# Kernel tuning notes

Hardware: AMD Instinct MI355X
Metric: run time of the kernel (lower is better)

Reference implementation:

```python
"""Hybrid decoder layer with parallel head groups (Hymba-style integration).

One layer: RMSNorm -> a single combined input projection whose columns are split between
(A) a gated DeltaNet head group (short causal conv on q/k/v, per-head decay, chunked delta rule)
and (B) a forgetting-attention (FoX) head group (softmax attention plus a cumulative log-forget-gate
bias, swept in 128-query blocks). Both groups read the same normalised input. Their outputs are
concatenated over heads into a single output projection and added to the residual. This is followed
by RMSNorm -> SwiGLU FFN -> residual add, then a sigmoid-gated per-layer input embedding added to the
residual, and a final RMSNorm.

Inputs:  x (BATCH, SEQ, D_MODEL) float32, p (DEPTH, BATCH, SEQ, 256) float32, plus weights.
Output:  (BATCH, SEQ, D_MODEL)
"""
import jax, jax.numpy as jnp
from jax import lax
import numpy as np

D_MODEL = 1024
BATCH = 8
SEQ = 2048
DEPTH = 1

PLE_DIM = 256
MIX_WIDTH = D_MODEL
GDN_WIDTH = D_MODEL // 2
GDN_HEAD_DIM = 128
GDN_HEADS = GDN_WIDTH // GDN_HEAD_DIM
FOX_WIDTH = MIX_WIDTH - GDN_WIDTH
FOX_HEAD_DIM = 64
FOX_HEADS = FOX_WIDTH // FOX_HEAD_DIM
CONV_WIDTH = 4
CHUNK = 64
Q_BLOCK = 128
D_FF = -(-8 * D_MODEL // (3 * 256)) * 256
EPS = 1e-6

IN_SIZES = [3 * GDN_WIDTH, GDN_WIDTH, GDN_HEADS, GDN_HEADS, 3 * FOX_WIDTH, FOX_HEADS]
D_IN = sum(IN_SIZES)
IN_SPLITS = [sum(IN_SIZES[:i + 1]) for i in range(len(IN_SIZES) - 1)]


def rmsnorm(x, w):
    xf = x.astype(jnp.float32)
    y = xf * lax.rsqrt(jnp.mean(xf * xf, axis=-1, keepdims=True) + EPS)
    return (y * w.astype(jnp.float32)).astype(x.dtype)


def l2norm(x):
    return x * lax.rsqrt(jnp.sum(x * x, axis=-1, keepdims=True) + EPS)


def causal_depthwise_conv(x, w):
    c = x.shape[-1]
    return lax.conv_general_dilated(
        x, w.astype(x.dtype)[:, None, :], window_strides=(1,),
        padding=[(CONV_WIDTH - 1, 0)], dimension_numbers=('NWC', 'WIO', 'NWC'),
        feature_group_count=c)


def gated_delta_rule(q, k, v, g, beta):
    '''Chunked gated delta rule. q,k (B,S,H,dk), v (B,S,H,dv), g log-decay (B,S,H), beta (B,S,H).
    S_t = exp(g_t) (I - beta_t k_t k_t^T) S_{t-1} + beta_t k_t v_t^T ;  o_t = S_t^T q_t.'''
    b, s, h, dk = q.shape
    dv = v.shape[-1]
    n = s // CHUNK

    def chunk(t):
        return jnp.moveaxis(t.reshape((b, n, CHUNK, h) + t.shape[3:]), 3, 2)

    q = chunk(q * (dk ** -0.5))
    k, v, g, beta = chunk(k), chunk(v), chunk(g), chunk(beta)
    gc = jnp.cumsum(g, axis=-1)
    lower = jnp.tril(jnp.ones((CHUNK, CHUNK), bool))
    strict = jnp.tril(jnp.ones((CHUNK, CHUNK), bool), -1)
    diff = gc[..., :, None] - gc[..., None, :]
    decay = jnp.where(lower, jnp.exp(jnp.where(lower, diff, 0.0)), 0.0)
    kb = k * beta[..., None]
    vb = v * beta[..., None]
    kk = jnp.einsum('bnhid,bnhjd->bnhij', kb, k) * decay
    a_mat = jnp.where(strict, kk, 0.0) + jnp.eye(CHUNK, dtype=kk.dtype)
    rhs = jnp.concatenate([vb, kb * jnp.exp(gc)[..., None]], axis=-1)
    sol = lax.linalg.triangular_solve(a_mat, rhs, left_side=True, lower=True, unit_diagonal=True)
    u, w = sol[..., :dv], sol[..., dv:]
    qk = jnp.where(lower, jnp.einsum('bnhid,bnhjd->bnhij', q, k) * decay, 0.0)

    def step(state, xs):
        q_c, k_c, u_c, w_c, gc_c, qk_c = xs
        v_new = u_c - jnp.einsum('bhcd,bhde->bhce', w_c, state)
        o = (jnp.einsum('bhcd,bhde->bhce', q_c * jnp.exp(gc_c)[..., None], state)
             + jnp.einsum('bhij,bhje->bhie', qk_c, v_new))
        g_last = gc_c[..., -1]
        k_dec = k_c * jnp.exp(g_last[..., None] - gc_c)[..., None]
        state = state * jnp.exp(g_last)[..., None, None] + jnp.einsum('bhcd,bhce->bhde', k_dec, v_new)
        return state, o

    xs = tuple(jnp.moveaxis(t, 1, 0) for t in (q, k, u, w, gc, qk))
    state0 = jnp.zeros((b, h, dk, dv), jnp.float32)
    _, o = lax.scan(step, state0, xs)
    o = jnp.moveaxis(jnp.moveaxis(o, 0, 1), 2, 3)
    return o.reshape(b, s, h, dv)


def forgetting_attention(q, k, v, log_f):
    '''FoX: softmax(q.k/sqrt(d) + c_t - c_s) over s<=t, c = cumsum(log f). q,k,v (B,S,H,d), log_f (B,S,H).'''
    b, s, h, d = q.shape
    scale = d ** -0.5
    c = jnp.cumsum(log_f.astype(jnp.float32), axis=1).transpose(0, 2, 1)
    q, k, v = (t.transpose(0, 2, 1, 3) for t in (q, k, v))
    outs = []
    for blk in range(s // Q_BLOCK):
        q0, q1 = blk * Q_BLOCK, (blk + 1) * Q_BLOCK
        logits = jnp.einsum('bhqd,bhkd->bhqk', q[:, :, q0:q1], k[:, :, :q1],
                            preferred_element_type=jnp.float32) * scale
        logits = logits + c[:, :, q0:q1, None] - c[:, :, None, :q1]
        causal = jnp.arange(q0, q1)[:, None] >= jnp.arange(q1)[None, :]
        logits = jnp.where(causal, logits, -jnp.inf)
        prob = jax.nn.softmax(logits, axis=-1)
        outs.append(jnp.einsum('bhqk,bhkd->bhqd', prob.astype(v.dtype), v[:, :, :q1]))
    o = jnp.concatenate(outs, axis=2)
    return o.transpose(0, 2, 1, 3)


def setup_inputs(seed: int = 0) -> dict:
    key = jax.random.key(seed)
    ks = jax.random.split(key, 20)
    f32 = jnp.float32
    nrm = lambda k, shape, s: jax.random.normal(k, shape, f32) * s
    gain = lambda k, shape: 1.0 + 0.1 * jax.random.normal(k, shape, f32)
    dt = jnp.exp(jax.random.uniform(ks[5], (DEPTH, GDN_HEADS), f32) * (np.log(0.1) - np.log(0.001)) + np.log(0.001))
    dt_bias = dt + jnp.log(-jnp.expm1(-dt))
    return {
        'x': nrm(ks[0], (BATCH, SEQ, D_MODEL), 1.0),
        'p': nrm(ks[1], (DEPTH, BATCH, SEQ, PLE_DIM), 1.0),
        'attn_norm_w': gain(ks[2], (DEPTH, D_MODEL)),
        'w_in': nrm(ks[3], (DEPTH, D_MODEL, D_IN), D_MODEL ** -0.5),
        'conv_w': nrm(ks[4], (DEPTH, CONV_WIDTH, 3 * GDN_WIDTH), CONV_WIDTH ** -0.5),
        'a_log': jnp.log(jax.random.uniform(ks[6], (DEPTH, GDN_HEADS), f32, 1.0, 16.0)),
        'dt_bias': dt_bias,
        'gdn_norm_w': gain(ks[7], (DEPTH, GDN_HEAD_DIM)),
        'fox_f_bias': 3.0 + 0.5 * jax.random.normal(ks[8], (DEPTH, FOX_HEADS), f32),
        'w_out': nrm(ks[9], (DEPTH, MIX_WIDTH, D_MODEL), MIX_WIDTH ** -0.5),
        'ffn_norm_w': gain(ks[10], (DEPTH, D_MODEL)),
        'w_gate_up': nrm(ks[11], (DEPTH, D_MODEL, 2 * D_FF), D_MODEL ** -0.5),
        'w_down': nrm(ks[12], (DEPTH, D_FF, D_MODEL), D_FF ** -0.5),
        'ple_norm_w': gain(ks[13], (DEPTH, D_MODEL)),
        'w_ple_gate': nrm(ks[14], (DEPTH, D_MODEL, D_MODEL), D_MODEL ** -0.5),
        'w_ple_proj': nrm(ks[15], (DEPTH, PLE_DIM, D_MODEL), PLE_DIM ** -0.5),
        'final_norm_w': gain(ks[16], (D_MODEL,)),
    }


def reference(x, p, attn_norm_w, w_in, conv_w, a_log, dt_bias, gdn_norm_w, fox_f_bias, w_out,
              ffn_norm_w, w_gate_up, w_down, ple_norm_w, w_ple_gate, w_ple_proj, final_norm_w):
    b, s, _ = x.shape
    f32 = jnp.float32
    h = x
    for i in range(DEPTH):
        xn = rmsnorm(h, attn_norm_w[i])
        proj = xn @ w_in[i]
        g_qkv, g_z, g_a, g_b, f_qkv, f_f = jnp.split(proj, IN_SPLITS, axis=-1)

        g_qkv = jax.nn.silu(causal_depthwise_conv(g_qkv, conv_w[i])).astype(f32)
        gq, gk, gv = jnp.split(g_qkv.reshape(b, s, 3 * GDN_HEADS, GDN_HEAD_DIM), 3, axis=2)
        gq, gk = l2norm(gq), l2norm(gk)
        beta = jax.nn.sigmoid(g_b.astype(f32))
        g_decay = -jnp.exp(a_log[i].astype(f32)) * jax.nn.softplus(g_a.astype(f32) + dt_bias[i].astype(f32))
        o_g = gated_delta_rule(gq, gk, gv, g_decay, beta)
        o_g = o_g * lax.rsqrt(jnp.mean(o_g * o_g, axis=-1, keepdims=True) + EPS) * gdn_norm_w[i].astype(f32)
        o_g = o_g * jax.nn.silu(g_z.astype(f32)).reshape(b, s, GDN_HEADS, GDN_HEAD_DIM)
        o_g = o_g.reshape(b, s, GDN_WIDTH).astype(h.dtype)

        fq, fk, fv = jnp.split(f_qkv.reshape(b, s, 3 * FOX_HEADS, FOX_HEAD_DIM), 3, axis=2)
        log_f = jax.nn.log_sigmoid(f_f.astype(f32) + fox_f_bias[i].astype(f32))
        o_f = forgetting_attention(fq, fk, fv, log_f).reshape(b, s, FOX_WIDTH).astype(h.dtype)

        h = h + jnp.concatenate([o_g, o_f], axis=-1) @ w_out[i]

        hn = rmsnorm(h, ffn_norm_w[i])
        gate, up = jnp.split(hn @ w_gate_up[i], 2, axis=-1)
        h = h + (jax.nn.silu(gate) * up) @ w_down[i]

        ple_gate = jax.nn.sigmoid(rmsnorm(h, ple_norm_w[i]) @ w_ple_gate[i])
        h = h + ple_gate * (p[i] @ w_ple_proj[i])
    return rmsnorm(h, final_norm_w)
```

## Files before the change

kernel.hip:

```cpp
#include <hip/hip_runtime.h>
#include <hip/hip_cooperative_groups.h>
#include <cstdio>
#include <cstdint>
namespace cg = cooperative_groups;

typedef unsigned short u16;
typedef __attribute__((ext_vector_type(8))) short bf16x8;
typedef __attribute__((ext_vector_type(4))) float f32x4;

#define NTOK 16384
#define SEQ 2048
#define DM 1024
#define DFF 2816
#define PROJW 3072
#define NIN_PAD 3712
#define EPSV 1e-6f
#define NPHASE 10
#define SMEM_MAIN 73728

struct P {
  const float *x, *p, *attn_norm_w, *w_in, *conv_w, *a_log, *dt_bias, *gdn_norm_w, *fox_f_bias, *w_out,
      *ffn_norm_w, *w_gate_up, *w_down, *ple_norm_w, *w_ple_gate, *w_ple_proj, *final_norm_w;
  float* h;
  u16 *wt_in, *wt_out, *wt_gu, *wt_down, *wt_pg, *wt_pp;
// ... 80 lines not shown
    v[i] = *(const float4*)&src[(size_t)row * DM + i * 256 + lane * 4];
    ss += v[i].x * v[i].x + v[i].y * v[i].y + v[i].z * v[i].z + v[i].w * v[i].w;
  }
#pragma unroll
  for (int off = 32; off >= 1; off >>= 1) ss += __shfl_xor(ss, off);
  const float r = rsqrtf(ss * (1.f / DM) + EPSV);
#pragma unroll
  for (int i = 0; i < 4; i++) {
    const int col = i * 256 + lane * 4;
    float4 wv = *(const float4*)&w[col];
    float y0 = v[i].x * r * wv.x, y1 = v[i].y * r * wv.y, y2 = v[i].z * r * wv.z, y3 = v[i].w * r * wv.w;
    if (dstb) {
      uint2 o; o.x = pack2(y0, y1); o.y = pack2(y2, y3);
      *(uint2*)&dstb[(size_t)row * DM + col] = o;
    } else {
      *(float4*)&dstf[(size_t)row * DM + col] = make_float4(y0, y1, y2, y3);
    }
  }
}

__device__ void phase_prep(const P& p, unsigned char* smem) {
  float* tile = (float*)smem;
  if (blockIdx.x == 0 && threadIdx.x < 16) p.counters[threadIdx.x] = 0u;
  for (int i = blockIdx.x * 256 + threadIdx.x; i < 3 * NTOK; i += gridDim.x * 256) p.rss[i] = 0.f;
  for (int it = blockIdx.x; it < 16 * 58; it += gridDim.x) transpose_item(p.w_in, 3600, p.wt_in, 1024, it % 16, it / 16, 0, tile);
  const int wave = threadIdx.x >> 6, lane = threadIdx.x & 63;
  for (int rb = blockIdx.x; rb < NTOK / 8; rb += gridDim.x) {
    const int row = rb * 8 + wave * 2;
    float4 v0[4], v1[4];
#pragma unroll
    for (int i = 0; i < 4; i++) {
      v0[i] = *(const float4*)&p.x[(size_t)row * DM + i * 256 + lane * 4];
      v1[i] = *(const float4*)&p.x[(size_t)(row + 1) * DM + i * 256 + lane * 4];
    }
    const float4 pv0 = *(const float4*)&p.p[(size_t)row * 256 + lane * 4];
    const float4 pv1 = *(const float4*)&p.p[(size_t)(row + 1) * 256 + lane * 4];
    float s0 = 0.f, s1 = 0.f;
#pragma unroll
    for (int i = 0; i < 4; i++) {
      s0 += v0[i].x * v0[i].x + v0[i].y * v0[i].y + v0[i].z * v0[i].z + v0[i].w * v0[i].w;
      s1 += v1[i].x * v1[i].x + v1[i].y * v1[i].y + v1[i].z * v1[i].z + v1[i].w * v1[i].w;
    }
#pragma unroll
    for (int off = 32; off >= 1; off >>= 1) { s0 += __shfl_xor(s0, off); s1 += __shfl_xor(s1, off); }
    const float r0 = rsqrtf(s0 * (1.f / DM) + EPSV), r1 = rsqrtf(s1 * (1.f / DM) + EPSV);
#pragma unroll
    for (int i = 0; i < 4; i++) {
      const int col = i * 256 + lane * 4;
      const float4 wv = *(const float4*)&p.attn_norm_w[col];
      uint2 o;
      o.x = pack2(v0[i].x * r0 * wv.x, v0[i].y * r0 * wv.y); o.y = pack2(v0[i].z * r0 * wv.z, v0[i].w * r0 * wv.w);
      *(uint2*)&p.actA[(size_t)row * DM + col] = o;
      o.x = pack2(v1[i].x * r1 * wv.x, v1[i].y * r1 * wv.y); o.y = pack2(v1[i].z * r1 * wv.z, v1[i].w * r1 * wv.w);
      *(uint2*)&p.actA[(size_t)(row + 1) * DM + col] = o;
    }
    uint2 o; o.x = pack2(pv0.x, pv0.y); o.y = pack2(pv0.z, pv0.w);
    *(uint2*)&p.pb[(size_t)row * 256 + lane * 4] = o;
    o.x = pack2(pv1.x, pv1.y); o.y = pack2(pv1.z, pv1.w);
    *(uint2*)&p.pb[(size_t)(row + 1) * 256 + lane * 4] = o;
  }
}

__device__ void phase_rmsnorm(const float* src, const float* w, u16* dstb, float* dstf) {
  const int wave = threadIdx.x >> 6;
  for (int rb = blockIdx.x; rb < NTOK / 4; rb += gridDim.x) rmsnorm_row(src, w, dstb, dstf, rb * 4 + wave);
}

__device__ void phase_final(const P& p) {
  const int wave = threadIdx.x >> 6, lane = threadIdx.x & 63;
  for (int rb = blockIdx.x; rb < NTOK / 4; rb += gridDim.x) {
    const int row = rb * 4 + wave;
    const float r = rsqrtf(p.rss[2 * NTOK + row] * (1.f / DM) + EPSV);
#pragma unroll
    for (int i = 0; i < 4; i++) {
      const int col = i * 256 + lane * 4;
      float4 v = *(const float4*)&p.h[(size_t)row * DM + col];
      const float4 wv = *(const float4*)&p.final_norm_w[col];
      v.x *= r * wv.x; v.y *= r * wv.y; v.z *= r * wv.z; v.w *= r * wv.w;
      *(float4*)&p.h[(size_t)row * DM + col] = v;
    }
  }
}

#define GK 64
struct GemmSmem { u16 a[2][128 * GK]; u16 b[2][128 * GK]; };

template <bool SWAP>
__device__ __forceinline__ void gemm_tile(const u16* __restrict__ A, int lda, const u16* __restrict__ Bt, int ldb,
                                          int K, int m0, int n0, GemmSmem& s, f32x4 (&acc)[4][4]) {
  int tid = threadIdx.x;
  asm volatile("" : "+v"(tid));
  const int lane = tid & 63, wave = tid >> 6;
  const int wr = wave >> 1, wc = wave & 1;
  const int l15 = lane & 15, g = lane >> 4;
  const int nk = K / GK;
  const int drow = 8 * wave + (lane >> 3);
  const int dchunk = (lane & 7) ^ ((4 * (wave & 1) + (lane >> 4)) & 7);
  const u16* Ap = A + (size_t)(m0 + drow) * lda + dchunk * 8;
  const u16* Bp = Bt + (size_t)(n0 + drow) * ldb + dchunk * 8;
  const size_t sa = (size_t)32 * lda, sb = (size_t)32 * ldb;
#define G_DMA(bufi, koff) do { \
    _Pragma("unroll") for (int _i = 0; _i < 4; _i++) { \
      __builtin_amdgcn_global_load_lds((const unsigned*)(Ap + _i * sa + (koff)), (unsigned*)&s.a[bufi][(32 * _i + 8 * wave) * GK], 16, 0, 0); \
      __builtin_amdgcn_global_load_lds((const unsigned*)(Bp + _i * sb + (koff)), (unsigned*)&s.b[bufi][(32 * _i + 8 * wave) * GK], 16, 0, 0); \
    } } while (0)
  const int fo0 = l15 * GK + ((g ^ (l15 >> 1)) * 8);
  const int fo1 = l15 * GK + (((4 + g) ^ (l15 >> 1)) * 8);
  G_DMA(0, 0);
  asm volatile("s_waitcnt vmcnt(0)" ::: "memory");
  __builtin_amdgcn_s_barrier();
  asm volatile("" ::: "memory");
  for (int kt = 0; kt < nk; kt++) {
    const int buf = kt & 1;
    if (kt + 1 < nk) { if (buf) G_DMA(0, (kt + 1) * GK); else G_DMA(1, (kt + 1) * GK); }
    const u16* sa_ = &s.a[buf][(wr * 64) * GK];
    const u16* sb_ = &s.b[buf][(wc * 64) * GK];
#pragma unroll
    for (int ks = 0; ks < 2; ks++) {
      const int fo = ks ? fo1 : fo0;
      bf16x8 af[4], bfr[4];
#pragma unroll
      for (int mi = 0; mi < 4; mi++) af[mi] = *(const bf16x8*)&sa_[mi * 16 * GK + fo];
#pragma unroll
      for (int ni = 0; ni < 4; ni++) bfr[ni] = *(const bf16x8*)&sb_[ni * 16 * GK + fo];
#pragma unroll
      for (int mi = 0; mi < 4; mi++)
#pragma unroll
        for (int ni = 0; ni < 4; ni++) acc[mi][ni] = SWAP ? mfma16(bfr[ni], af[mi], acc[mi][ni]) : mfma16(af[mi], bfr[ni], acc[mi][ni]);
    }
    asm volatile("s_waitcnt vmcnt(0) lgkmcnt(0)" ::: "memory");
    __builtin_amdgcn_s_barrier();
    asm volatile("" ::: "memory");
  }
}


#define G2K 32
struct Gemm2Smem { u16 a[3][256 * G2K]; u16 b[3][128 * G2K]; };

template <bool SWAP>
__device__ __forceinline__ void gemm256(const u16* __restrict__ A, int lda, const u16* __restrict__ Bt, int ldb,
                                        int K, int m0, int n0, Gemm2Smem& s, f32x4 (&acc)[8][4]) {
  int tid = threadIdx.x;
  asm volatile("" : "+v"(tid));
  const int lane = tid & 63, wave = tid >> 6;
  const int wr = wave >> 1, wc = wave & 1;
  const int l15 = lane & 15, g = lane >> 4;
  const int nk = K / G2K;
  const int drow = 16 * wave + (lane >> 2);
  const int dchunk = (lane & 3) ^ g;
  const u16* Ap = A + (size_t)(m0 + drow) * lda + dchunk * 8;
  const u16* Bp = Bt + (size_t)(n0 + drow) * ldb + dchunk * 8;
  const size_t sa = (size_t)64 * lda, sb = (size_t)64 * ldb;
#define G2_DMA(st, koff) do { \
    _Pragma("unroll") for (int _i = 0; _i < 4; _i++) \
      __builtin_amdgcn_global_load_lds((const unsigned*)(Ap + _i * sa + (koff)), (unsigned*)&s.a[st][(64 * _i + 16 * wave) * G2K], 16, 0, 0); \
    _Pragma("unroll") for (int _i = 0; _i < 2; _i++) \
      __builtin_amdgcn_global_load_lds((const unsigned*)(Bp + _i * sb + (koff)), (unsigned*)&s.b[st][(64 * _i + 16 * wave) * G2K], 16, 0, 0); \
  } while (0)
  const int fo = l15 * G2K + ((g ^ ((l15 >> 2) & 3)) * 8);
  asm volatile("s_waitcnt lgkmcnt(0)" ::: "memory");
  __builtin_amdgcn_s_barrier();
  asm volatile("" ::: "memory");
  G2_DMA(0, 0);
  if (nk > 1) G2_DMA(1, G2K);
  int st = 0;
  for (int kt = 0; kt < nk; kt++) {
    if (kt + 1 < nk) asm volatile("s_waitcnt vmcnt(6)" ::: "memory");
    else asm volatile("s_waitcnt vmcnt(0)" ::: "memory");
    __builtin_amdgcn_s_barrier();
    asm volatile("" ::: "memory");
    if (kt + 2 < nk) {
      const int st2 = (st >= 1) ? st - 1 : 2;
      if (st2 == 0) G2_DMA(0, (kt + 2) * G2K); else if (st2 == 1) G2_DMA(1, (kt + 2) * G2K); else G2_DMA(2, (kt + 2) * G2K);
    }
    const u16* sa_ = &s.a[0][0] + st * (256 * G2K) + (wr * 128) * G2K + fo;
    const u16* sb_ = &s.b[0][0] + st * (128 * G2K) + (wc * 64) * G2K + fo;
    bf16x8 af[8], bfr[4];
#pragma unroll
    for (int mi = 0; mi < 8; mi++) af[mi] = *(const bf16x8*)&sa_[mi * 16 * G2K];
#pragma unroll
    for (int ni = 0; ni < 4; ni++) bfr[ni] = *(const bf16x8*)&sb_[ni * 16 * G2K];
#pragma unroll
    for (int mi = 0; mi < 8; mi++)
#pragma unroll
      for (int ni = 0; ni < 4; ni++) acc[mi][ni] = SWAP ? mfma16(bfr[ni], af[mi], acc[mi][ni]) : mfma16(af[mi], bfr[ni], acc[mi][ni]);
    st = (st == 2) ? 0 : st + 1;
  }
}
#define ZERO_ACC8(acc) _Pragma("unroll") for (int _i = 0; _i < 8; _i++) _Pragma("unroll") for (int _j = 0; _j < 4; _j++) acc[_i][_j] = (f32x4){0.f, 0.f, 0.f, 0.f};

#define ZERO_ACC(acc) _Pragma("unroll") for (int _i = 0; _i < 4; _i++) _Pragma("unroll") for (int _j = 0; _j < 4; _j++) acc[_i][_j] = (f32x4){0.f, 0.f, 0.f, 0.f};

template <int NMI>
__device__ __forceinline__ void row_sumsq_add(f32x4 (&sq)[NMI][4], float* rss, int row0, int l15, int g) {
#pragma unroll
  for (int mi = 0; mi < NMI; mi++) {
    float v = 0.f;
#pragma unroll
    for (int ni = 0; ni < 4; ni++) v += (sq[mi][ni][0] + sq[mi][ni][1]) + (sq[mi][ni][2] + sq[mi][ni][3]);
    v += __shfl_xor(v, 16);
    v += __shfl_xor(v, 32);
    if (g == 0) atomicAdd(&rss[row0 + mi * 16 + l15], v);
  }
}

__device__ void phase_inproj(const P& p, unsigned char* smem) {
  Gemm2Smem& s = *(Gemm2Smem*)smem;
  const int lane = threadIdx.x & 63, wave = threadIdx.x >> 6, wr = wave >> 1, wc = wave & 1, l15 = lane & 15, g = lane >> 4;
  const int ntiles = 64 * 29;
  for (int tl = blockIdx.x; tl < ntiles; tl += gridDim.x) {
    const int mt = tl & 63, nt = tl >> 6;
    const int m0 = mt * 256, n0 = nt * 128;
    f32x4 acc[8][4];
    ZERO_ACC8(acc);
    if (nt >= 24 && nt < 28) {
      gemm256<false>(p.actA, DM, p.wt_in, DM, DM, m0, n0, s, acc);
#pragma unroll
      for (int mi = 0; mi < 8; mi++)
#pragma unroll
        for (int ni = 0; ni < 4; ni++) {
          const int rowb = m0 + wr * 128 + mi * 16 + g * 4;
          const int col = n0 + wc * 64 + ni * 16 + l15;
          const int cc = col - 3072, hh = cc >> 6, d = cc & 63;
          const int b = rowb >> 11, sq = rowb & 2047;
          uint2 o; o.x = pack2(acc[mi][ni][0], acc[mi][ni][1]); o.y = pack2(acc[mi][ni][2], acc[mi][ni][3]);
          *(uint2*)&p.vt[((size_t)((b * 8 + hh) * 64 + d)) * SEQ + sq] = o;
        }
    } else {
      gemm256<true>(p.actA, DM, p.wt_in, DM, DM, m0, n0, s, acc);
#pragma unroll
      for (int mi = 0; mi < 8; mi++)
#pragma unroll
        for (int ni = 0; ni < 4; ni++) {
          const int row = m0 + wr * 128 + mi * 16 + l15;
          const int col = n0 + wc * 64 + ni * 16 + g * 4;
          if (nt < 24) {
            uint2 o; o.x = pack2(acc[mi][ni][0], acc[mi][ni][1]); o.y = pack2(acc[mi][ni][2], acc[mi][ni][3]);
            *(uint2*)&p.proj[(size_t)row * PROJW + col] = o;
          } else if (col < 3600) {
            *(float4*)&p.gates[(size_t)row * 16 + (col - 3584)] = make_float4(acc[mi][ni][0], acc[mi][ni][1], acc[mi][ni][2], acc[mi][ni][3]);
          }
        }
    }
  }
}

__device__ void phase_outproj(const P& p, unsigned char* smem) {
  Gemm2Smem& s = *(Gemm2Smem*)smem;
  const int lane = threadIdx.x & 63, wave = threadIdx.x >> 6, wr = wave >> 1, wc = wave & 1, l15 = lane & 15, g = lane >> 4;
  for (int tl = blockIdx.x; tl < 64 * 8; tl += gridDim.x) {
    const int mt = tl & 63, nt = tl >> 6;
    const int m0 = mt * 256, n0 = nt * 128;
    f32x4 acc[8][4];
    ZERO_ACC8(acc);
    gemm256<true>(p.actA, DM, p.wt_out, DM, DM, m0, n0, s, acc);
#pragma unroll
    for (int mi = 0; mi < 8; mi++)
#pragma unroll
      for (int ni = 0; ni < 4; ni++) {
        const size_t idx = (size_t)(m0 + wr * 128 + mi * 16 + l15) * DM + n0 + wc * 64 + ni * 16 + g * 4;
        const float4 xv = *(const float4*)&p.x[idx];
        const float h0 = xv.x + acc[mi][ni][0], h1 = xv.y + acc[mi][ni][1], h2 = xv.z + acc[mi][ni][2], h3 = xv.w + acc[mi][ni][3];
        *(float4*)&p.h[idx] = make_float4(h0, h1, h2, h3);
        uint2 o; o.x = pack2(h0, h1); o.y = pack2(h2, h3);
        *(uint2*)&p.hb[idx] = o;
        acc[mi][ni] = (f32x4){h0 * h0, h1 * h1, h2 * h2, h3 * h3};
      }
    row_sumsq_add(acc, p.rss, m0 + wr * 128, l15, g);
  }
}

__device__ void phase_gateup(const P& p, unsigned char* smem) {
  Gemm2Smem& s = *(Gemm2Smem*)smem;
  u16* act = p.proj;
  const int lane = threadIdx.x & 63, wave = threadIdx.x >> 6, wr = wave >> 1, wc = wave & 1, l15 = lane & 15, g = lane >> 4;
  for (int tl = blockIdx.x; tl < 64 * 44; tl += gridDim.x) {
    const int mt = tl & 63, nt = tl >> 6;
    const int m0 = mt * 256, n0 = nt * 128;
    f32x4 acc[8][4];
    ZERO_ACC8(acc);
    gemm256<true>(p.hb, DM, p.wt_gu, DM, DM, m0, n0, s, acc);
#pragma unroll
    for (int mi = 0; mi < 8; mi++) {
      const int row = m0 + wr * 128 + mi * 16 + l15;
      const float rs = rsqrtf(p.rss[row] * (1.f / DM) + EPSV);
#pragma unroll
      for (int ni = 0; ni < 2; ni++) {
        const int col = 64 * nt + 32 * wc + 16 * ni + g * 4;
        float v[4];
#pragma unroll
        for (int r = 0; r < 4; r++) v[r] = siluf(acc[mi][ni][r] * rs) * (acc[mi][ni + 2][r] * rs);
        uint2 o; o.x = pack2(v[0], v[1]); o.y = pack2(v[2], v[3]);
        *(uint2*)&act[(size_t)row * DFF + col] = o;
      }
    }
  }
}

__device__ void phase_down(const P& p, unsigned char* smem) {
  Gemm2Smem& s = *(Gemm2Smem*)smem;
  const u16* act = p.proj;
  const int lane = threadIdx.x & 63, wave = threadIdx.x >> 6, wr = wave >> 1, wc = wave & 1, l15 = lane & 15, g = lane >> 4;
  for (int tl = blockIdx.x; tl < 64 * 8; tl += gridDim.x) {
    const int mt = tl & 63, nt = tl >> 6;
    const int m0 = mt * 256, n0 = nt * 128;
    f32x4 acc[8][4];
    ZERO_ACC8(acc);
    gemm256<true>(act, DFF, p.wt_down, DFF, DFF, m0, n0, s, acc);
#pragma unroll
    for (int mi = 0; mi < 8; mi++)
#pragma unroll
      for (int ni = 0; ni < 4; ni++) {
        const size_t idx = (size_t)(m0 + wr * 128 + mi * 16 + l15) * DM + n0 + wc * 64 + ni * 16 + g * 4;
        const float4 hv = *(const float4*)&p.h[idx];
        const float h0 = hv.x + acc[mi][ni][0], h1 = hv.y + acc[mi][ni][1], h2 = hv.z + acc[mi][ni][2], h3 = hv.w + acc[mi][ni][3];
        *(float4*)&p.h[idx] = make_float4(h0, h1, h2, h3);
        uint2 o; o.x = pack2(h0, h1); o.y = pack2(h2, h3);
        *(uint2*)&p.actA[idx] = o;
        acc[mi][ni] = (f32x4){h0 * h0, h1 * h1, h2 * h2, h3 * h3};
      }
    row_sumsq_add(acc, p.rss + NTOK, m0 + wr * 128, l15, g);
  }
}

__device__ void phase_ple(const P& p, unsigned char* smem) {
  GemmSmem& s = *(GemmSmem*)smem;
// ... 399 lines not shown
  if (n > 0) {
    int lb = l15 * SLD + 8 * g;
    asm volatile("" : "+v"(lb));
#pragma unroll
    for (int ne = 0; ne < 2; ne++) {
#pragma unroll
      for (int ks = 0; ks < 4; ks++) {
        const bf16x8 bs = *(const bf16x8*)&Sb[lb + 16 * ne * SLD + ks * 32];
        st[0][ne] = mfma16(z.mf[0][ks], bs, st[0][ne]);
        st[1][ne] = mfma16(z.mf[1][ks], bs, st[1][ne]);
      }
    }
  }
  if (n + 1 < 32) {
    u16* gS = p.gS + (size_t)(unit + 1) * 16384;
    int lsl = l15 * SLD + 32 * w + 4 * g, lsg = (32 * eq + l15) * 128 + 32 * w + 4 * g;
    asm volatile("" : "+v"(lsl), "+v"(lsg));
#pragma unroll
    for (int md = 0; md < 2; md++)
#pragma unroll
      for (int ne = 0; ne < 2; ne++) {
        uint2 o; o.x = pack2(st[md][ne][0], st[md][ne][1]); o.y = pack2(st[md][ne][2], st[md][ne][3]);
        *(uint2*)&Sn[lsl + 16 * ne * SLD + 16 * md] = o;
        *(uint2*)&gS[lsg + 16 * ne * 128 + 16 * md] = o;
      }
  }
  asm volatile("s_waitcnt lgkmcnt(0)" ::: "memory");
  __builtin_amdgcn_s_barrier();
  asm volatile("" ::: "memory");
}

__device__ void scan_unit(const P& p, int item, ScanSmem& s) {
  int tid = threadIdx.x;
  asm volatile("" : "+v"(tid));
  const int lane = tid & 63, w = tid >> 6;
  const int l15 = lane & 15, g = lane >> 4;
  const int bh = item >> 2, eq = item & 3;
  const int u0 = bh * 32;
  f32x4 st[2][2];
#pragma unroll
  for (int md = 0; md < 2; md++)
#pragma unroll
    for (int ne = 0; ne < 2; ne++) st[md][ne] = (f32x4){0.f, 0.f, 0.f, 0.f};
  ScanSet z0, z1, z2, z3;
  scan_load(p, u0 + 0, eq, w, l15, g, z0);
  scan_load(p, u0 + 1, eq, w, l15, g, z1);
  scan_load(p, u0 + 2, eq, w, l15, g, z2);
  unsigned tacc = 0u, tprev = 0u;
  __builtin_amdgcn_s_setprio(3);
#pragma unroll 1
  for (int n = 0; n < 32; n += 4) {
    tacc += tprev;
    tprev = 0u;
    if (n + 8 < 32) {
      tprev = scan_touch(p, u0 + n + 8, lane) + scan_touch(p, u0 + n + 9, lane) + scan_touch(p, u0 + n + 10, lane) +
              scan_touch(p, u0 + n + 11, lane);
    }
    scan_load(p, u0 + n + 3, eq, w, l15, g, z3);
    scan_step(p, u0 + n, n, eq, w, l15, g, s, st, z0);
    if (n + 4 < 32) scan_load(p, u0 + n + 4, eq, w, l15, g, z0);
    scan_step(p, u0 + n + 1, n + 1, eq, w, l15, g, s, st, z1);
    if (n + 4 < 32) scan_load(p, u0 + n + 5, eq, w, l15, g, z1);
    scan_step(p, u0 + n + 2, n + 2, eq, w, l15, g, s, st, z2);
    if (n + 4 < 32) scan_load(p, u0 + n + 6, eq, w, l15, g, z2);
    scan_step(p, u0 + n + 3, n + 3, eq, w, l15, g, s, st, z3);
  }
  __builtin_amdgcn_s_setprio(0);
  asm volatile("" :: "v"(tacc));
}

#define OLD 136
struct GoutSmem { float ssq[4][64]; u16 ob[64 * OLD]; };

__device__ void gout_unit(const P& p, int unit, GoutSmem& s) {
  const int tid = threadIdx.x, lane = tid & 63, w = tid >> 6;
  const int l15 = lane & 15, g = lane >> 4;
  const int bh = unit >> 5, n = unit & 31;
  const int b = bh >> 2, h = bh & 3;
  const u16* gQ = p.gQ + (size_t)unit * 8192;
  const u16* gO = p.gO + (size_t)unit * 8192;
  const u16* gS = p.gS + (size_t)unit * 16384;
  f32x4 o[4][2];
#pragma unroll
  for (int mc = 0; mc < 4; mc++)
#pragma unroll
    for (int ne = 0; ne < 2; ne++) {
      float c[4];
      unpack4(*(const uint2*)&gO[(32 * w + 16 * ne + l15) * 64 + 16 * mc + 4 * g], c);
      o[mc][ne] = (f32x4){c[0], c[1], c[2], c[3]};
    }
  if (n > 0) {
    bf16x8 bs[2][4];
#pragma unroll
    for (int ne = 0; ne < 2; ne++)
#pragma unroll
      for (int ks = 0; ks < 4; ks++) bs[ne][ks] = *(const bf16x8*)&gS[(32 * w + 16 * ne + l15) * 128 + ks * 32 + 8 * g];
#pragma unroll
    for (int mc = 0; mc < 4; mc++) {
#pragma unroll
      for (int ks = 0; ks < 4; ks++) {
        const bf16x8 aq = *(const bf16x8*)&gQ[(16 * mc + l15) * 128 + ks * 32 + 8 * g];
        o[mc][0] = mfma16(aq, bs[0][ks], o[mc][0]);
        o[mc][1] = mfma16(aq, bs[1][ks], o[mc][1]);
      }
    }
  }
  const float gnw0 = p.gdn_norm_w[32 * w + l15], gnw1 = p.gdn_norm_w[32 * w + 16 + l15];
  __syncthreads();
#pragma unroll
  for (int mc = 0; mc < 4; mc++)
#pragma unroll
    for (int r = 0; r < 4; r++) {
      float sq = o[mc][0][r] * o[mc][0][r] + o[mc][1][r] * o[mc][1][r];
#pragma unroll
      for (int off = 1; off < 16; off <<= 1) sq += __shfl_xor(sq, off);
      if (l15 == 0) s.ssq[w][16 * mc + 4 * g + r] = sq;
    }
  __syncthreads();
#pragma unroll
  for (int mc = 0; mc < 4; mc++)
#pragma unroll
    for (int r = 0; r < 4; r++) {
      const int c = 16 * mc + 4 * g + r;
      const float tot = s.ssq[0][c] + s.ssq[1][c] + s.ssq[2][c] + s.ssq[3][c];
      const float rs = rsqrtf(tot * (1.f / 128.f) + EPSV);
      s.ob[c * OLD + 32 * w + l15] = f2bf(o[mc][0][r] * rs * gnw0);
      s.ob[c * OLD + 32 * w + 16 + l15] = f2bf(o[mc][1][r] * rs * gnw1);
    }
  __syncthreads();
  {
    const int t0 = b * SEQ + n * 64;
    const int c0 = tid >> 4, ch = tid & 15;
    const u16* zp = p.proj + (size_t)(t0 + c0) * PROJW + 1536 + h * 128 + ch * 8;
    u16* op = p.actA + (size_t)(t0 + c0) * DM + h * 128 + ch * 8;
#pragma unroll
    for (int i = 0; i < 4; i++) {
      float ov[8], zv[8];
      unpack8(*(const uint4*)&s.ob[(c0 + 16 * i) * OLD + ch * 8], ov);
      unpack8(*(const uint4*)(zp + (size_t)i * 16 * PROJW), zv);
      uint4 r;
      r.x = pack2(ov[0] * siluf(zv[0]), ov[1] * siluf(zv[1])); r.y = pack2(ov[2] * siluf(zv[2]), ov[3] * siluf(zv[3]));
      r.z = pack2(ov[4] * siluf(zv[4]), ov[5] * siluf(zv[5])); r.w = pack2(ov[6] * siluf(zv[6]), ov[7] * siluf(zv[7]));
      *(uint4*)(op + (size_t)i * 16 * DM) = r;
    }
  }
}

__device__ void phase_gout(const P& p, unsigned char* smem) {
  GoutSmem& s = *(GoutSmem*)smem;
  for (int u = blockIdx.x; u < 1024; u += gridDim.x) gout_unit(p, u, s);
}

#define LOG2E 1.4426950408889634f
#define ALD 72
struct AttnSmem { u16 k[2][64 * ALD]; u16 v[2][64 * ALD]; float ck[2][64]; };

__device__ void attn_unit(const P& p, int item, AttnSmem& s) {
  int tid = threadIdx.x;
  asm volatile("" : "+v"(tid));
  const int lane = tid & 63, w = tid >> 6;
  const int l15 = lane & 15, g = lane >> 4;
  const int qb = 15 - (item >> 6), bhf = item & 63;
  const int b = bhf >> 3, hf = bhf & 7;
  const int q0 = qb * 128 + 32 * w;
  const u16* qbase = p.proj + (size_t)(b * SEQ) * PROJW + 2048 + hf * 64;
  const u16* kbase = p.proj + (size_t)(b * SEQ) * PROJW + 2560 + hf * 64;
  const u16* vbase = p.vt + (size_t)bhf * 64 * SEQ;
  const float* cfb = p.cf + (size_t)bhf * SEQ;
  bf16x8 qf[2][2];
#pragma unroll
  for (int mi = 0; mi < 2; mi++)
#pragma unroll
    for (int ks = 0; ks < 2; ks++) qf[mi][ks] = *(const bf16x8*)&qbase[(size_t)(q0 + 16 * mi + l15) * PROJW + ks * 32 + g * 8];
  float cq[2], m[2], lsum[2];
  f32x4 O[2][4];
#pragma unroll
  for (int mi = 0; mi < 2; mi++) {
    cq[mi] = cfb[q0 + 16 * mi + l15] * LOG2E; m[mi] = -1e30f; lsum[mi] = 0.f;
#pragma unroll
    for (int nd = 0; nd < 4; nd++) O[mi][nd] = (f32x4){0.f, 0.f, 0.f, 0.f};
  }
  const int ntile = (q0 + 32 + 63) >> 6;
  const int ntile_blk = 2 * qb + 2;
  const int srow = tid >> 3, scol = (tid & 7) * 8;
  const u16* kg = kbase + (size_t)srow * PROJW + scol;
  const u16* vg = vbase + (size_t)srow * SEQ + scol;
  uint4 rk0, rk1, rv0, rv1;
  float rck = 0.f;
  rk0 = *(const uint4*)(kg); rk1 = *(const uint4*)(kg + (size_t)32 * PROJW);
  rv0 = *(const uint4*)(vg); rv1 = *(const uint4*)(vg + (size_t)32 * SEQ);
  if (tid < 64) rck = cfb[tid] * LOG2E;
  *(uint4*)&s.k[0][srow * ALD + scol] = rk0; *(uint4*)&s.k[0][(srow + 32) * ALD + scol] = rk1;
  *(uint4*)&s.v[0][srow * ALD + scol] = rv0; *(uint4*)&s.v[0][(srow + 32) * ALD + scol] = rv1;
  if (tid < 64) s.ck[0][tid] = rck;
  __syncthreads();
#pragma unroll 1
  for (int kt = 0; kt < ntile_blk; kt++) {
    const int k0 = kt * 64, buf = kt & 1;
    if (kt + 1 < ntile_blk) {
      rk0 = *(const uint4*)(kg + (size_t)(k0 + 64) * PROJW); rk1 = *(const uint4*)(kg + (size_t)(k0 + 96) * PROJW);
      rv0 = *(const uint4*)(vg + k0 + 64); rv1 = *(const uint4*)(vg + (size_t)32 * SEQ + k0 + 64);
      if (tid < 64) rck = cfb[k0 + 64 + tid] * LOG2E;
    }
    if (kt < ntile) {
      const u16* Ks = s.k[buf];
      const u16* Vs = s.v[buf];
      f32x4 ST[2][4];
#pragma unroll
      for (int t = 0; t < 4; t++) {
        const bf16x8 kf0 = *(const bf16x8*)&Ks[(16 * t + l15) * ALD + g * 8];
        const bf16x8 kf1 = *(const bf16x8*)&Ks[(16 * t + l15) * ALD + 32 + g * 8];
#pragma unroll
        for (int mi = 0; mi < 2; mi++) {
          f32x4 acc = {0.f, 0.f, 0.f, 0.f};
          acc = mfma16(kf0, qf[mi][0], acc);
          acc = mfma16(kf1, qf[mi][1], acc);
          ST[mi][t] = acc;
        }
      }
      float4 ck[4];
#pragma unroll
      for (int t = 0; t < 4; t++) ck[t] = *(const float4*)&s.ck[buf][16 * t + 4 * g];
      const bool diag = (kt == ntile - 1);
      bf16x8 pf[2][2];
#pragma unroll
      for (int mi = 0; mi < 2; mi++) {
        const int qpos = q0 + 16 * mi + l15;
        float mx = -1e30f;
#pragma unroll
        for (int t = 0; t < 4; t++) {
          const float ckv[4] = {ck[t].x, ck[t].y, ck[t].z, ck[t].w};
#pragma unroll
          for (int r = 0; r < 4; r++) {
            float lg = ST[mi][t][r] * (0.125f * LOG2E) + (cq[mi] - ckv[r]);
            if (diag && (k0 + 16 * t + 4 * g + r > qpos)) lg = -1e30f;
            ST[mi][t][r] = lg;
            mx = fmaxf(mx, lg);
          }
        }
        mx = fmaxf(mx, __shfl_xor(mx, 16));
        mx = fmaxf(mx, __shfl_xor(mx, 32));
        const float mn = fmaxf(m[mi], mx);
        const float alpha = __builtin_amdgcn_exp2f(m[mi] - mn);
        m[mi] = mn;
        float ps = 0.f;
#pragma unroll
        for (int t = 0; t < 4; t++)
#pragma unroll
          for (int r = 0; r < 4; r++) {
            const float pe = __builtin_amdgcn_exp2f(ST[mi][t][r] - mn);
            ST[mi][t][r] = pe;
            ps += pe;
          }
        lsum[mi] = lsum[mi] * alpha + ps;
#pragma unroll
        for (int kk = 0; kk < 2; kk++) {
          uint4 pk;
          pk.x = pack2(ST[mi][2 * kk][0], ST[mi][2 * kk][1]); pk.y = pack2(ST[mi][2 * kk][2], ST[mi][2 * kk][3]);
          pk.z = pack2(ST[mi][2 * kk + 1][0], ST[mi][2 * kk + 1][1]); pk.w = pack2(ST[mi][2 * kk + 1][2], ST[mi][2 * kk + 1][3]);
          pf[mi][kk] = __builtin_bit_cast(bf16x8, pk);
        }
#pragma unroll
        for (int r = 0; r < 4; r++) {
          const float ar = __shfl(alpha, 4 * g + r);
#pragma unroll
          for (int nd = 0; nd < 4; nd++) O[mi][nd][r] *= ar;
        }
      }
#pragma unroll
      for (int nd = 0; nd < 4; nd++)
#pragma unroll
        for (int kk = 0; kk < 2; kk++) {
          const uint2 vlo = *(const uint2*)&Vs[(16 * nd + l15) * ALD + 32 * kk + 4 * g];
          const uint2 vhi = *(const uint2*)&Vs[(16 * nd + l15) * ALD + 32 * kk + 16 + 4 * g];
          const bf16x8 vf = __builtin_bit_cast(bf16x8, make_uint4(vlo.x, vlo.y, vhi.x, vhi.y));
          O[0][nd] = mfma16(pf[0][kk], vf, O[0][nd]);
          O[1][nd] = mfma16(pf[1][kk], vf, O[1][nd]);
        }
    }
    if (kt + 1 < ntile_blk) {
      const int nb = buf ^ 1;
      *(uint4*)&s.k[nb][srow * ALD + scol] = rk0; *(uint4*)&s.k[nb][(srow + 32) * ALD + scol] = rk1;
      *(uint4*)&s.v[nb][srow * ALD + scol] = rv0; *(uint4*)&s.v[nb][(srow + 32) * ALD + scol] = rv1;
      if (tid < 64) s.ck[nb][tid] = rck;
    }
    __syncthreads();
  }
#pragma unroll
  for (int mi = 0; mi < 2; mi++) {
    float l = lsum[mi];
    l += __shfl_xor(l, 16);
    l += __shfl_xor(l, 32);
    const float inv = 1.f / l;
#pragma unroll
    for (int r = 0; r < 4; r++) {
      const float ir = __shfl(inv, 4 * g + r);
      const int t = b * SEQ + q0 + 16 * mi + 4 * g + r;
#pragma unroll
      for (int nd = 0; nd < 4; nd++) p.actA[(size_t)t * DM + 512 + hf * 64 + 16 * nd + l15] = f2bf(O[mi][nd][r] * ir);
    }
  }
}

__device__ void deferred_transpose(const P& p, int it, float* tile) {
  const int n1 = 16 * 16, n2 = n1 + 16 * 88, n3 = n2 + 44 * 16, n4 = n3 + 16 * 16;
  if (it < n1) { transpose_item(p.w_out, 1024, p.wt_out, 1024, it % 16, it / 16, 1, tile); }
  else if (it < n2) { int j = it - n1; transpose_item(p.w_gate_up, 2 * DFF, p.wt_gu, 1024, j % 16, j / 16, 2, tile, p.ffn_norm_w); }
  else if (it < n3) { int j = it - n2; transpose_item(p.w_down, 1024, p.wt_down, DFF, j % 44, j / 44, 1, tile); }
  else if (it < n4) { int j = it - n3; transpose_item(p.w_ple_gate, 1024, p.wt_pg, 1024, j % 16, j / 16, 1, tile, p.ple_norm_w); }
  else { int j = it - n4; transpose_item(p.w_ple_proj, 1024, p.wt_pp, 256, j % 4, j / 4, 1, tile); }
}
#define N_DEFER (16 * 16 + 16 * 88 + 44 * 16 + 16 * 16 + 4 * 16)

__device__ void phase_mixer(const P& p, unsigned char* smem, int rr) {
  volatile int* s_item_p = (volatile int*)(smem + SMEM_MAIN + 16);
  for (;;) {
    __syncthreads();
    if (threadIdx.x == 0) *s_item_p = (int)atomicAdd(&p.counters[rr], 1u);
    __syncthreads();
    const int item = *s_item_p;
    if (item >= NSCAN + 1024 + N_DEFER) break;
    if (item < NSCAN) { scan_unit(p, item, *(ScanSmem*)smem); }
    else if (item < NSCAN + 1024) { attn_unit(p, item - NSCAN, *(AttnSmem*)smem); }
    else { deferred_transpose(p, item - NSCAN - 1024, (float*)smem); }
  }
}

#define XB_TMO      128
#define XB_XCNT(j)  (256  + 64 * (j))
#define XB_XSUB(j)  (1280 + 64 * (j))
#define XB_XGEN(j)  (2304 + 64 * (j))
#define XB_TOP      3328
#define XB_TOPGEN   3392
#define XCD_BAR_WORDS 3456
#define XB_SPIN_CAP (1u << 20)
#define LAS __attribute__((address_space(3)))
__device__ __forceinline__ unsigned xb_ld(unsigned* p) { return __hip_atomic_load(p, __ATOMIC_RELAXED, __HIP_MEMORY_SCOPE_AGENT); }
__device__ __forceinline__ unsigned xb_add(unsigned* p, unsigned v) { return __hip_atomic_fetch_add(p, v, __ATOMIC_RELAXED, __HIP_MEMORY_SCOPE_AGENT); }
__device__ __forceinline__ unsigned xb_xcc_id() { return (unsigned)__builtin_amdgcn_s_getreg((3 << 11) | 20) & 0xFu; }
#define XB_SPIN(cond, bar) do { unsigned _sp = 0; while (cond) { __builtin_amdgcn_s_sleep(1); \
    if ((++_sp & 255u) == 0u) { if (xb_ld(&(bar)[XB_TMO])) break; if (_sp > XB_SPIN_CAP) { atomicAdd(&(bar)[XB_TMO], 1u); break; } } } } while (0)
struct XcdBarrier { unsigned* bar; unsigned x; volatile LAS unsigned* st; };
__device__ __forceinline__ XcdBarrier xcd_barrier_post(unsigned* bar, volatile LAS unsigned* st) {
  XcdBarrier b; b.bar = bar; b.x = xb_xcc_id(); b.st = st;
  if (threadIdx.x == 0) (void)xb_add(&bar[XB_XCNT(b.x)], 1u);
  return b;
}
__device__ __forceinline__ void xcd_barrier_complete(unsigned* bar, unsigned x, unsigned& nloc, unsigned& nx) {
  const unsigned G = gridDim.x * gridDim.y * gridDim.z;
  unsigned sum, cnt, mine, sp = 0u;
  for (;;) {
    sum = 0u; cnt = 0u; mine = 0u;
#pragma unroll
    for (unsigned j = 0; j < 16; ++j) { const unsigned c = xb_ld(&bar[XB_XCNT(j)]); sum += c; cnt += (c > 0u) ? 1u : 0u; mine = (j == x) ? c : mine; }
    if (sum == G) break;
    __builtin_amdgcn_s_sleep(1);
    if ((++sp & 255u) == 0u) { if (xb_ld(&bar[XB_TMO])) break; if (sp > XB_SPIN_CAP) { atomicAdd(&bar[XB_TMO], 1u); break; } }
  }
  nloc = mine > 0u ? mine : 1u; nx = cnt > 0u ? cnt : 1u;
}
__device__ __forceinline__ void xcd_barrier(const XcdBarrier& b) {
  asm volatile("s_waitcnt vmcnt(0)" ::: "memory");
  __syncthreads();
  if (threadIdx.x == 0) {
    unsigned* bar = b.bar;
    __builtin_amdgcn_s_waitcnt(0);
    unsigned nloc = b.st[0], nx = b.st[1];
    if (nloc == 0u) { xcd_barrier_complete(bar, b.x, nloc, nx); b.st[0] = nloc; b.st[1] = nx; }
    const unsigned old = xb_add(&bar[XB_XSUB(b.x)], 1u);
    const unsigned gen = old / nloc;
    if (old + 1u == (gen + 1u) * nloc) {
      __builtin_amdgcn_fence(__ATOMIC_RELEASE, "agent");
      asm volatile("s_waitcnt vmcnt(0)" ::: "memory");
      const unsigned og = xb_add(&bar[XB_TOP], 1u);
      const unsigned tg = og / nx;
      if (og + 1u == (tg + 1u) * nx) xb_add(&bar[XB_TOPGEN], 1u);
      else XB_SPIN(xb_ld(&bar[XB_TOPGEN]) == tg, bar);
      __builtin_amdgcn_fence(__ATOMIC_ACQUIRE, "agent");
      xb_add(&bar[XB_XGEN(b.x)], 1u);
      asm volatile("s_waitcnt vmcnt(0)" ::: "memory");
    } else {
      XB_SPIN(xb_ld(&bar[XB_XGEN(b.x)]) == gen, bar);
      __builtin_amdgcn_fence(__ATOMIC_ACQUIRE, "agent");
      asm volatile("s_waitcnt vmcnt(0)" ::: "memory");
    }
  }
  __syncthreads();
}

__global__ void __launch_bounds__(256, 2) mega(P p, int lo, int hi) {
  __shared__ __attribute__((aligned(16))) unsigned char smem[SMEM_MAIN + 32];
  cg::grid_group grid = cg::this_grid();
  uint4* xbw = (uint4*)(smem + SMEM_MAIN);
  if (threadIdx.x == 0) *xbw = make_uint4(0u, 0u, 0u, 0u);
  __syncthreads();
  XcdBarrier xb = xcd_barrier_post(p.bar, (volatile LAS unsigned*)xbw);
  if (hi < 0) grid.sync();
#define SEAM(k) if (lo <= k && k + 1 < hi) xcd_barrier(xb);
#if !defined(ONLY) || ONLY == 0
  if (lo <= 0 && 0 < hi) phase_prep(p, smem);
#endif
  SEAM(0)
#if !defined(ONLY) || ONLY == 1
  if (lo <= 1 && 1 < hi) phase_inproj(p, smem);
#endif
  SEAM(1)
#if !defined(ONLY) || ONLY == 2
  if (lo <= 2 && 2 < hi) phase_gdnprep(p, smem);
#endif
  SEAM(2)
#if !defined(ONLY) || ONLY == 3
  if (lo <= 3 && 3 < hi) phase_mixer(p, smem, 0);
#endif
  SEAM(3)
#if !defined(ONLY) || ONLY == 4
  if (lo <= 4 && 4 < hi) phase_gout(p, smem);
#endif
  SEAM(4)
#if !defined(ONLY) || ONLY == 5
  if (lo <= 5 && 5 < hi) phase_outproj(p, smem);
#endif
  SEAM(5)
#if !defined(ONLY) || ONLY == 6
  if (lo <= 6 && 6 < hi) phase_gateup(p, smem);
#endif
  SEAM(6)
#if !defined(ONLY) || ONLY == 7
  if (lo <= 7 && 7 < hi) phase_down(p, smem);
#endif
  SEAM(7)
#if !defined(ONLY) || ONLY == 8
  if (lo <= 8 && 8 < hi) phase_ple(p, smem);
#endif
  SEAM(8)
  if (lo <= 9 && 9 < hi) phase_final(p);
}

static_assert(sizeof(GemmSmem) <= SMEM_MAIN && sizeof(Gemm2Smem) <= SMEM_MAIN && sizeof(GdnSmem) <= SMEM_MAIN && sizeof(ScanSmem) <= SMEM_MAIN &&
              sizeof(GoutSmem) <= SMEM_MAIN && sizeof(AttnSmem) <= SMEM_MAIN && 64 * 65 * 4 <= SMEM_MAIN, "smem");
// ... 54 lines not shown
```

Baseline: 1.089 ms.

## Stream attention K/V tiles via async global-to-LDS loads with 4-stage swizzled pipeline

Replaces the register-staged double-buffered K/V/forget-gate loading in the FoX attention unit with direct global_load_lds DMA into a 4-stage LDS ring, prefetching three tiles ahead and using vmcnt waits plus one barrier per tile. The K/V layout moves from padded rows to XOR-swizzled 64-wide rows, and the key rows are permuted to match, so the causal mask index and the cumulative-gate reads change accordingly. The GEMM DMA macro is also simplified to index stages arithmetically instead of branching. The goal is to hide global-load latency and drop the VGPR staging and extra LDS store pass, at the cost of more LDS per block and fragile hand-tuned wait counts.

```diff
diff --git a/kernel.hip b/kernel.hip
--- a/kernel.hip
+++ b/kernel.hip
@@ -256,18 +256,21 @@
   const u16* Ap = A + (size_t)(m0 + drow) * lda + dchunk * 8;
   const u16* Bp = Bt + (size_t)(n0 + drow) * ldb + dchunk * 8;
   const size_t sa = (size_t)64 * lda, sb = (size_t)64 * ldb;
+  u16* const sa0 = &s.a[0][0] + (16 * wave) * G2K;
+  u16* const sb0 = &s.b[0][0] + (16 * wave) * G2K;
 #define G2_DMA(st, koff) do { \
+    u16* _da = sa0 + (st) * (256 * G2K); u16* _db = sb0 + (st) * (128 * G2K); \
     _Pragma("unroll") for (int _i = 0; _i < 4; _i++) \
-      __builtin_amdgcn_global_load_lds((const unsigned*)(Ap + _i * sa + (koff)), (unsigned*)&s.a[st][(64 * _i + 16 * wave) * G2K], 16, 0, 0); \
+      __builtin_amdgcn_global_load_lds((const unsigned*)(Ap + _i * sa + (koff)), (unsigned*)(_da + 64 * _i * G2K), 16, 0, 0); \
     _Pragma("unroll") for (int _i = 0; _i < 2; _i++) \
-      __builtin_amdgcn_global_load_lds((const unsigned*)(Bp + _i * sb + (koff)), (unsigned*)&s.b[st][(64 * _i + 16 * wave) * G2K], 16, 0, 0); \
+      __builtin_amdgcn_global_load_lds((const unsigned*)(Bp + _i * sb + (koff)), (unsigned*)(_db + 64 * _i * G2K), 16, 0, 0); \
   } while (0)
   const int fo = l15 * G2K + ((g ^ ((l15 >> 2) & 3)) * 8);
   asm volatile("s_waitcnt lgkmcnt(0)" ::: "memory");
   __builtin_amdgcn_s_barrier();
   asm volatile("" ::: "memory");
-  G2_DMA(0, 0);
-  if (nk > 1) G2_DMA(1, G2K);
+#pragma unroll 1
+  for (int j = 0; j < 2; j++) G2_DMA(j, j * G2K);
   int st = 0;
   for (int kt = 0; kt < nk; kt++) {
     if (kt + 1 < nk) asm volatile("s_waitcnt vmcnt(6)" ::: "memory");
@@ -276,7 +279,7 @@
     asm volatile("" ::: "memory");
     if (kt + 2 < nk) {
       const int st2 = (st >= 1) ? st - 1 : 2;
-      if (st2 == 0) G2_DMA(0, (kt + 2) * G2K); else if (st2 == 1) G2_DMA(1, (kt + 2) * G2K); else G2_DMA(2, (kt + 2) * G2K);
+      G2_DMA(st2, (kt + 2) * G2K);
     }
     const u16* sa_ = &s.a[0][0] + st * (256 * G2K) + (wr * 128) * G2K + fo;
     const u16* sb_ = &s.b[0][0] + st * (128 * G2K) + (wc * 64) * G2K + fo;
@@ -982,8 +985,8 @@
 }
 
 #define LOG2E 1.4426950408889634f
-#define ALD 72
-struct AttnSmem { u16 k[2][64 * ALD]; u16 v[2][64 * ALD]; float ck[2][64]; };
+#define ANST 4
+struct AttnSmem { u16 k[ANST][64 * 64 + 128]; u16 v[ANST][64 * 64]; };
 
 __device__ void attn_unit(const P& p, int item, AttnSmem& s) {
   int tid = threadIdx.x;
@@ -1006,40 +1009,64 @@
   f32x4 O[2][4];
 #pragma unroll
   for (int mi = 0; mi < 2; mi++) {
-    cq[mi] = cfb[q0 + 16 * mi + l15] * LOG2E; m[mi] = -1e30f; lsum[mi] = 0.f;
+    cq[mi] = cfb[q0 + 16 * mi + l15]; m[mi] = -1e30f; lsum[mi] = 0.f;
 #pragma unroll
     for (int nd = 0; nd < 4; nd++) O[mi][nd] = (f32x4){0.f, 0.f, 0.f, 0.f};
   }
+  asm volatile("" :: "v"(cq[0]), "v"(cq[1]), "v"(qf[0][0]), "v"(qf[0][1]), "v"(qf[1][0]), "v"(qf[1][1]));
   const int ntile = (q0 + 32 + 63) >> 6;
   const int ntile_blk = 2 * qb + 2;
-  const int srow = tid >> 3, scol = (tid & 7) * 8;
-  const u16* kg = kbase + (size_t)srow * PROJW + scol;
-  const u16* vg = vbase + (size_t)srow * SEQ + scol;
-  uint4 rk0, rk1, rv0, rv1;
-  float rck = 0.f;
-  rk0 = *(const uint4*)(kg); rk1 = *(const uint4*)(kg + (size_t)32 * PROJW);
-  rv0 = *(const uint4*)(vg); rv1 = *(const uint4*)(vg + (size_t)32 * SEQ);
-  if (tid < 64) rck = cfb[tid] * LOG2E;
-  *(uint4*)&s.k[0][srow * ALD + scol] = rk0; *(uint4*)&s.k[0][(srow + 32) * ALD + scol] = rk1;
-  *(uint4*)&s.v[0][srow * ALD + scol] = rv0; *(uint4*)&s.v[0][(srow + 32) * ALD + scol] = rv1;
-  if (tid < 64) s.ck[0][tid] = rck;
-  __syncthreads();
+  const int drow = 8 * w + (lane >> 3);
+  const int dchunk = (lane & 7) ^ ((4 * (w & 1) + (lane >> 4)) & 7);
+  const u16* kg = kbase + (size_t)drow * PROJW + dchunk * 8;
+  const u16* vg = vbase + (size_t)drow * SEQ + dchunk * 8;
+  const float* cg_ = cfb + lane;
+  u16* const skw = &s.k[0][0] + (8 * w) * 64;
+  u16* const svw = &s.v[0][0] + (8 * w) * 64;
+#define A_DMA(st, kk0) do { \
+    u16* _dk = skw + (st) * (64 * 64 + 128); u16* _dv = svw + (st) * (64 * 64); \
+    __builtin_amdgcn_global_load_lds((const unsigned*)(kg + (size_t)(kk0) * PROJW), (unsigned*)(_dk), 16, 0, 0); \
+    __builtin_amdgcn_global_load_lds((const unsigned*)(kg + (size_t)((kk0) + 32) * PROJW), (unsigned*)(_dk + 32 * 64), 16, 0, 0); \
+    __builtin_amdgcn_global_load_lds((const unsigned*)(vg + (kk0)), (unsigned*)(_dv), 16, 0, 0); \
+    __builtin_amdgcn_global_load_lds((const unsigned*)(vg + (size_t)32 * SEQ + (kk0)), (unsigned*)(_dv + 32 * 64), 16, 0, 0); \
+    __builtin_amdgcn_global_load_lds((const unsigned*)(cg_ + (kk0)), (unsigned*)(&s.k[0][0] + (st) * (64 * 64 + 128) + 64 * 64), 4, 0, 0); \
+  } while (0)
+  {
+    const int npro = (ntile_blk > 2) ? 3 : 2;
+#pragma unroll 1
+    for (int j = 0; j < npro; j++) A_DMA(j, j * 64);
+  }
+  int ko[4][2];
+#pragma unroll
+  for (int t = 0; t < 4; t++) {
+    const int row = 32 * (t >> 1) + 8 * (l15 >> 2) + 4 * (t & 1) + (l15 & 3);
+    const int sw = (row >> 1) & 7;
+    ko[t][0] = row * 64 + ((g ^ sw) * 8);
+    ko[t][1] = row * 64 + (((4 + g) ^ sw) * 8);
+  }
+  const int swz = l15 >> 1;
+  int vo[2];
+  vo[0] = l15 * 64 + ((g ^ swz) * 8);
+  vo[1] = l15 * 64 + (((4 + g) ^ swz) * 8);
 #pragma unroll 1
   for (int kt = 0; kt < ntile_blk; kt++) {
-    const int k0 = kt * 64, buf = kt & 1;
-    if (kt + 1 < ntile_blk) {
-      rk0 = *(const uint4*)(kg + (size_t)(k0 + 64) * PROJW); rk1 = *(const uint4*)(kg + (size_t)(k0 + 96) * PROJW);
-      rv0 = *(const uint4*)(vg + k0 + 64); rv1 = *(const uint4*)(vg + (size_t)32 * SEQ + k0 + 64);
-      if (tid < 64) rck = cfb[k0 + 64 + tid] * LOG2E;
-    }
+    const int k0 = kt * 64, st = kt & 3;
+    const int rem = ntile_blk - 1 - kt;
+    if (rem >= 2) asm volatile("s_waitcnt vmcnt(10)" ::: "memory");
+    else if (rem == 1) asm volatile("s_waitcnt vmcnt(5)" ::: "memory");
+    else asm volatile("s_waitcnt vmcnt(0)" ::: "memory");
+    asm volatile("s_waitcnt lgkmcnt(0)" ::: "memory");
+    __builtin_amdgcn_s_barrier();
+    asm volatile("" ::: "memory");
+    if (kt + 3 < ntile_blk) { const int st3 = (kt + 3) & 3; A_DMA(st3, k0 + 192); }
     if (kt < ntile) {
-      const u16* Ks = s.k[buf];
-      const u16* Vs = s.v[buf];
+      const u16* Ks = s.k[st];
+      const u16* Vs = s.v[st];
       f32x4 ST[2][4];
 #pragma unroll
       for (int t = 0; t < 4; t++) {
-        const bf16x8 kf0 = *(const bf16x8*)&Ks[(16 * t + l15) * ALD + g * 8];
-        const bf16x8 kf1 = *(const bf16x8*)&Ks[(16 * t + l15) * ALD + 32 + g * 8];
+        const bf16x8 kf0 = *(const bf16x8*)&Ks[ko[t][0]];
+        const bf16x8 kf1 = *(const bf16x8*)&Ks[ko[t][1]];
 #pragma unroll
         for (int mi = 0; mi < 2; mi++) {
           f32x4 acc = {0.f, 0.f, 0.f, 0.f};
@@ -1048,9 +1075,13 @@
           ST[mi][t] = acc;
         }
       }
-      float4 ck[4];
-#pragma unroll
-      for (int t = 0; t < 4; t++) ck[t] = *(const float4*)&s.ck[buf][16 * t + 4 * g];
+      f32x4 ck[4];
+      {
+        const unsigned cka = (unsigned)(size_t)(&Ks[64 * 64]) + 32u * g;
+        asm volatile("ds_read_b128 %0, %4\n\tds_read_b128 %1, %4 offset:16\n\tds_read_b128 %2, %4 offset:128\n\t"
+                     "ds_read_b128 %3, %4 offset:144\n\ts_waitcnt lgkmcnt(0)"
+                     : "=&v"(ck[0]), "=&v"(ck[1]), "=&v"(ck[2]), "=&v"(ck[3]) : "v"(cka) : "memory");
+      }
       const bool diag = (kt == ntile - 1);
       bf16x8 pf[2][2];
 #pragma unroll
@@ -1059,11 +1090,11 @@
         float mx = -1e30f;
 #pragma unroll
         for (int t = 0; t < 4; t++) {
-          const float ckv[4] = {ck[t].x, ck[t].y, ck[t].z, ck[t].w};
+          const float ckv[4] = {ck[t][0], ck[t][1], ck[t][2], ck[t][3]};
 #pragma unroll
           for (int r = 0; r < 4; r++) {
-            float lg = ST[mi][t][r] * (0.125f * LOG2E) + (cq[mi] - ckv[r]);
-            if (diag && (k0 + 16 * t + 4 * g + r > qpos)) lg = -1e30f;
+            float lg = ST[mi][t][r] * (0.125f * LOG2E) + (cq[mi] - ckv[r]) * LOG2E;
+            if (diag && (k0 + 32 * (t >> 1) + 8 * g + 4 * (t & 1) + r > qpos)) lg = -1e30f;
             ST[mi][t][r] = lg;
             mx = fmaxf(mx, lg);
           }
@@ -1101,20 +1132,11 @@
       for (int nd = 0; nd < 4; nd++)
 #pragma unroll
         for (int kk = 0; kk < 2; kk++) {
-          const uint2 vlo = *(const uint2*)&Vs[(16 * nd + l15) * ALD + 32 * kk + 4 * g];
-          const uint2 vhi = *(const uint2*)&Vs[(16 * nd + l15) * ALD + 32 * kk + 16 + 4 * g];
-          const bf16x8 vf = __builtin_bit_cast(bf16x8, make_uint4(vlo.x, vlo.y, vhi.x, vhi.y));
+          const bf16x8 vf = *(const bf16x8*)&Vs[16 * nd * 64 + vo[kk]];
           O[0][nd] = mfma16(pf[0][kk], vf, O[0][nd]);
           O[1][nd] = mfma16(pf[1][kk], vf, O[1][nd]);
         }
     }
-    if (kt + 1 < ntile_blk) {
-      const int nb = buf ^ 1;
-      *(uint4*)&s.k[nb][srow * ALD + scol] = rk0; *(uint4*)&s.k[nb][(srow + 32) * ALD + scol] = rk1;
-      *(uint4*)&s.v[nb][srow * ALD + scol] = rv0; *(uint4*)&s.v[nb][(srow + 32) * ALD + scol] = rv1;
-      if (tid < 64) s.ck[nb][tid] = rck;
-    }
-    __syncthreads();
   }
 #pragma unroll
   for (int mi = 0; mi < 2; mi++) {
```

After: 1.078 ms, median of 2. About the same (-1.0%).
